# Performance work log

Measured on AMD Instinct MI355X. Metric: run time of the kernel, lower is better.

## Reference

```python
"""Hybrid decoder block (Hymba-style parallel head groups) over all positions.

Each layer:
  1. pre-RMSNorm -> ONE combined input projection whose columns are partitioned into
     [FoX q | FoX k | FoX v | FoX forget logits | RG-LRU input branch | RG-LRU gate branch]
     - head group A: forgetting attention (FoX), 8 heads x 128, QK-norm, logit bias
       c_t - c_s with c = cumsum(log sigmoid(forget logits)), causal, 128-query blocks
     - head group B: Griffin recurrent block, 1024 channels in 8 blocks of 128:
       width-4 causal depthwise conv -> RG-LRU (associative scan) -> * gelu(gate branch)
     per-group output RMSNorm (learned gains), concatenation, ONE output projection, residual add
  2. pre-RMSNorm -> cross-attention (4 heads x 128, QK-norm) into 256 memory tokens, residual add
  3. pre-RMSNorm -> dense SwiGLU FFN (hidden 5632), residual add

Inputs:  x (BATCH, SEQ, D_MODEL) f32, mem (BATCH, 256, D_MODEL) f32, per-layer parameters
         stacked along a leading DEPTH axis.
Output:  (BATCH, SEQ, D_MODEL)
"""
import math
import jax, jax.numpy as jnp
from jax import lax

D_MODEL = 2048
BATCH = 4
SEQ = 2048
DEPTH = 1

N_MEM = 256
HEAD_DIM = 128
FOX_HEADS = 8
FOX_W = FOX_HEADS * HEAD_DIM
LRU_W = D_MODEL - FOX_W
LRU_BLOCKS = 8
LRU_BLOCK = LRU_W // LRU_BLOCKS
LRU_C = 8.0
CONV_W = 4
MIX_W = FOX_W + LRU_W
IN_W = 3 * FOX_W + FOX_HEADS + 2 * LRU_W
XATT_HEADS = 4
XATT_W = XATT_HEADS * HEAD_DIM
FFN_HIDDEN = int(math.ceil((8 * D_MODEL / 3) / 256) * 256)
Q_BLOCK = 128
RMS_EPS = 1e-6

SPLITS = (FOX_W, 2 * FOX_W, 3 * FOX_W, 3 * FOX_W + FOX_HEADS, 3 * FOX_W + FOX_HEADS + LRU_W)


def rmsnorm(x, g):
    xf = x.astype(jnp.float32)
    y = xf * lax.rsqrt(jnp.mean(xf * xf, axis=-1, keepdims=True) + RMS_EPS)
    return (y * g.astype(jnp.float32)).astype(x.dtype)


def forgetting_attention(q, k, v, c):
    """q, k, v: (B, H, S, dh); c: (B, H, S) float32 cumulative log forget gates.
    logit[t, s] = q_t.k_s / sqrt(dh) + c_t - c_s for s <= t; swept over 128-query blocks."""
    B, H, S, dh = q.shape
    nb = S // Q_BLOCK
    scale = 1.0 / math.sqrt(dh)
    qb = q.reshape(B, H, nb, Q_BLOCK, dh).transpose(2, 0, 1, 3, 4)
    cb = c.reshape(B, H, nb, Q_BLOCK).transpose(2, 0, 1, 3)
    k_pos = jnp.arange(S)

    def one_block(args):
        q_i, c_i, i = args
        s = jnp.einsum('bhqd,bhkd->bhqk', q_i, k, preferred_element_type=jnp.float32) * scale
        s = s + c_i[..., None] - c[:, :, None, :]
        q_pos = i * Q_BLOCK + jnp.arange(Q_BLOCK)
        causal = k_pos[None, :] <= q_pos[:, None]
        s = jnp.where(causal, s, -jnp.inf)
        p = jax.nn.softmax(s, axis=-1)
        return jnp.einsum('bhqk,bhkd->bhqd', p.astype(v.dtype), v)

    o = lax.map(one_block, (qb, cb, jnp.arange(nb)))
    return o.transpose(1, 2, 0, 3, 4).reshape(B, H, S, dh)


def causal_depthwise_conv(u, w, b):
    """u: (B, S, C); w: (CONV_W, C), tap CONV_W-1 is the current position; b: (C,)."""
    S = u.shape[1]
    up = jnp.pad(u, ((0, 0), (CONV_W - 1, 0), (0, 0)))
    return b + sum(w[j] * up[:, j:j + S] for j in range(CONV_W))


def rg_lru(u, w_ra, b_ra, w_ri, b_ri, lam):
    """Real-gated linear recurrent unit. u: (B, S, LRU_W).
    r = sigmoid(blockdiag(W_a) u + b_a), i = sigmoid(blockdiag(W_x) u + b_x),
    log a = -LRU_C * r * softplus(-lam), h_t = a_t h_{t-1} + sqrt(1 - a_t^2) (i_t u_t)."""
    B, S, W = u.shape
    ub = u.reshape(B, S, LRU_BLOCKS, LRU_BLOCK)
    r = jax.nn.sigmoid(jnp.einsum('bsnc,ncd->bsnd', ub, w_ra).reshape(B, S, W) + b_ra)
    i = jax.nn.sigmoid(jnp.einsum('bsnc,ncd->bsnd', ub, w_ri).reshape(B, S, W) + b_ri)
    log_a = -LRU_C * r.astype(jnp.float32) * jax.nn.softplus(-lam.astype(jnp.float32))
    a = jnp.exp(log_a)
    b_in = jnp.sqrt(-jnp.expm1(2.0 * log_a)) * (i * u).astype(jnp.float32)

    def combine(left, right):
        a1, b1 = left
        a2, b2 = right
        return a1 * a2, a2 * b1 + b2

    _, h = lax.associative_scan(combine, (a, b_in), axis=1)
    return h.astype(u.dtype)


def setup_inputs(seed: int = 0) -> dict:
    key = jax.random.key(seed)
    ks = jax.random.split(key, 32)
    f32 = jnp.float32

    def nrm(k, shape, scale):
        return jax.random.normal(k, shape, f32) * scale

    def gain(k, shape):
        return 1.0 + 0.02 * jax.random.normal(k, shape, f32)

    L = DEPTH
    a_c = jax.random.uniform(ks[13], (L, LRU_W), f32, 0.9, 0.999)
    s_lam = a_c ** (1.0 / LRU_C)
    lam = jnp.log(s_lam) - jnp.log1p(-s_lam)
    return {
        "x": nrm(ks[0], (BATCH, SEQ, D_MODEL), 1.0),
        "mem": nrm(ks[1], (BATCH, N_MEM, D_MODEL), 1.0),
        "g_mix": gain(ks[2], (L, D_MODEL)),
        "w_in": nrm(ks[3], (L, D_MODEL, IN_W), D_MODEL ** -0.5),
        "b_f": jax.random.uniform(ks[4], (L, FOX_HEADS), f32, 3.0, 5.0),
        "g_q": gain(ks[5], (L, HEAD_DIM)),
        "g_k": gain(ks[6], (L, HEAD_DIM)),
        "conv_w": nrm(ks[7], (L, CONV_W, LRU_W), CONV_W ** -0.5),
        "conv_b": nrm(ks[8], (L, LRU_W), 0.02),
        "w_ra": nrm(ks[9], (L, LRU_BLOCKS, LRU_BLOCK, LRU_BLOCK), LRU_BLOCK ** -0.5),
        "b_ra": nrm(ks[10], (L, LRU_W), 0.02),
        "w_ri": nrm(ks[11], (L, LRU_BLOCKS, LRU_BLOCK, LRU_BLOCK), LRU_BLOCK ** -0.5),
        "b_ri": nrm(ks[12], (L, LRU_W), 0.02),
        "lam": lam,
        "g_fox_out": gain(ks[14], (L, FOX_W)),
        "g_lru_out": gain(ks[15], (L, LRU_W)),
        "w_out": nrm(ks[16], (L, MIX_W, D_MODEL), MIX_W ** -0.5),
        "g_xattn": gain(ks[17], (L, D_MODEL)),
        "g_mem": gain(ks[18], (L, D_MODEL)),
        "w_cq": nrm(ks[19], (L, D_MODEL, XATT_W), D_MODEL ** -0.5),
        "w_ckv": nrm(ks[20], (L, D_MODEL, 2 * XATT_W), D_MODEL ** -0.5),
        "g_cq": gain(ks[21], (L, HEAD_DIM)),
        "g_ck": gain(ks[22], (L, HEAD_DIM)),
        "w_co": nrm(ks[23], (L, XATT_W, D_MODEL), XATT_W ** -0.5),
        "g_ffn": gain(ks[24], (L, D_MODEL)),
        "w_gate_up": nrm(ks[25], (L, D_MODEL, 2 * FFN_HIDDEN), D_MODEL ** -0.5),
        "w_down": nrm(ks[26], (L, FFN_HIDDEN, D_MODEL), FFN_HIDDEN ** -0.5),
    }


def reference(x, mem, g_mix, w_in, b_f, g_q, g_k, conv_w, conv_b, w_ra, b_ra, w_ri, b_ri,
              lam, g_fox_out, g_lru_out, w_out, g_xattn, g_mem, w_cq, w_ckv, g_cq, g_ck,
              w_co, g_ffn, w_gate_up, w_down):
    B, S, _ = x.shape
    M = mem.shape[1]
    for l in range(DEPTH):
        h = rmsnorm(x, g_mix[l])
        proj = h @ w_in[l]
        q, k, v, f_logit, u, gate = jnp.split(proj, SPLITS, axis=-1)
        q = rmsnorm(q.reshape(B, S, FOX_HEADS, HEAD_DIM), g_q[l]).transpose(0, 2, 1, 3)
        k = rmsnorm(k.reshape(B, S, FOX_HEADS, HEAD_DIM), g_k[l]).transpose(0, 2, 1, 3)
        v = v.reshape(B, S, FOX_HEADS, HEAD_DIM).transpose(0, 2, 1, 3)
        log_f = jax.nn.log_sigmoid((f_logit + b_f[l]).astype(jnp.float32))
        c = lax.cumsum(log_f, axis=1).transpose(0, 2, 1)
        o_fox = forgetting_attention(q, k, v, c)
        o_fox = o_fox.transpose(0, 2, 1, 3).reshape(B, S, FOX_W)

        u = causal_depthwise_conv(u, conv_w[l], conv_b[l])
        y_lru = rg_lru(u, w_ra[l], b_ra[l], w_ri[l], b_ri[l], lam[l]) * jax.nn.gelu(gate)

        mix = jnp.concatenate([rmsnorm(o_fox, g_fox_out[l]), rmsnorm(y_lru, g_lru_out[l])], axis=-1)
        x = x + mix @ w_out[l]

        hq = rmsnorm(x, g_xattn[l])
        mn = rmsnorm(mem, g_mem[l])
        cq = rmsnorm((hq @ w_cq[l]).reshape(B, S, XATT_HEADS, HEAD_DIM), g_cq[l])
        ck, cv = jnp.split(mn @ w_ckv[l], 2, axis=-1)
        ck = rmsnorm(ck.reshape(B, M, XATT_HEADS, HEAD_DIM), g_ck[l])
        cv = cv.reshape(B, M, XATT_HEADS, HEAD_DIM)
        s = jnp.einsum('bshd,bmhd->bhsm', cq, ck, preferred_element_type=jnp.float32) / math.sqrt(HEAD_DIM)
        p = jax.nn.softmax(s, axis=-1)
        o_x = jnp.einsum('bhsm,bmhd->bshd', p.astype(cv.dtype), cv).reshape(B, S, XATT_W)
        x = x + o_x @ w_co[l]

        hf = rmsnorm(x, g_ffn[l])
        f_gate, f_up = jnp.split(hf @ w_gate_up[l], 2, axis=-1)
        x = x + (jax.nn.silu(f_gate) * f_up) @ w_down[l]
    return x
```

## Files before the change

### kernel.hip

```cpp
#include <hip/hip_runtime.h>
#include <hip/hip_bf16.h>
#include <hip/hip_cooperative_groups.h>
#include <cstdio>
#include <cstdint>
namespace cg = cooperative_groups;


template <int K> __device__ __forceinline__ float shx(float v) { static_assert(K < 32, "use sum32"); return __int_as_float(__builtin_amdgcn_ds_swizzle(__float_as_int(v), (K << 10) | 0x1f)); }
__device__ __forceinline__ float sum32(float v) { auto rr = __builtin_amdgcn_permlane32_swap(__float_as_uint(v), __float_as_uint(v), false, false); return __uint_as_float(rr[0]) + __uint_as_float(rr[1]); }
constexpr int WTAB_OFF = 147456 - 256, XBST_OFF = 147456 - 512;
__device__ __forceinline__ int hw_slot() { return (int)(__builtin_amdgcn_s_getreg((5 << 11) | 4) & 63u); }
__device__ __forceinline__ int my_tid() {
    const int slot = hw_slot();
    const int wave = __builtin_amdgcn_readfirstlane(*(volatile __attribute__((address_space(3))) int*)(unsigned)(WTAB_OFF + slot * 4));
    int l; asm volatile("v_mbcnt_lo_u32_b32 %0, -1, 0\n\tv_mbcnt_hi_u32_b32 %0, -1, %0" : "=v"(l));
    return wave * 64 + l;
}
namespace pg8 {
#define PG8_LAS __attribute__((address_space(3)))
typedef unsigned short bf16_t;
typedef short bf16x8 __attribute__((ext_vector_type(8)));
typedef float f32x4 __attribute__((ext_vector_type(4)));
typedef unsigned u32x4 __attribute__((ext_vector_type(4)));
constexpr int BM = 256, BK = 64, HALF = 128, HTB = HALF * BK * 2  , STAGE_BYTES = 8 * HTB, NXCD = 8, WGM = 8;

__host__ __device__ __forceinline__ int lds_byte(int r, int c) { const int st = (r >> 4) * 2 + (c >> 5), rr = r & 15, cc = c & 31, ob = rr * 64 + cc * 2; return st * 1024 + (ob ^ (((ob >> 9) & 1) << 5)); }
__host__ __device__ __forceinline__ void stage_rc(int b, int& R, int& C) { const int st = b / 1024, sb = b % 1024, swz = sb ^ (((sb >> 9) & 1) << 5); R = (st >> 1) * 16 + swz / 64; C = (st & 1) * 32 + (swz % 64) / 2; }
__host__ __device__ __forceinline__ int perm32(int rho) { const int n = rho >> 4, i = rho & 15; return 8 * (i >> 2) + 4 * n + (i & 3); }

struct Unit { int pm, pn; };
struct Gemm { const bf16_t* A; const bf16_t* Bt; int M, N, K, lda, ldb; };

struct StaticOrder {
    int nM, nN, nwg, G, c;
    __host__ __device__ void init(int M, int N, int G_, int c_) { nM = M / BM; nN = N / BM; nwg = nM * nN; G = G_; c = c_; }
    __host__ __device__ bool next(int i, Unit& u) const {
        const long L = (long)i * G + c; if (L >= nwg) return false;
        int wgid = (int)L; { const int q = nwg / NXCD, r = nwg % NXCD, xcd = wgid % NXCD, off = wgid / NXCD; wgid = (xcd < r ? xcd * (q + 1) : r * (q + 1) + (xcd - r) * q) + off; }
        const int nig = WGM * nN, gid = wgid / nig, fm = gid * WGM, gsz = (nM - fm) < WGM ? (nM - fm) : WGM;
        u.pm = fm + ((wgid % nig) % gsz); u.pn = (wgid % nig) / gsz; return true;
    }
    __device__ __forceinline__ void a_ready(const Unit&) const {}
    __device__ __forceinline__ void done(const Unit&) const {}
};

__device__ __forceinline__ unsigned cvt_pk_bf16(float lo, float hi) { unsigned r; asm volatile("v_cvt_pk_bf16_f32 %0, %1, %2" : "=v"(r) : "v"(lo), "v"(hi)); return r; }

typedef float f32x2 __attribute__((ext_vector_type(2)));
constexpr float RMS_EPS = 1e-6f;
struct OneUnit {
    __device__ __forceinline__ bool next(int i, Unit& u) const { if (i != 0) return false; u.pm = 0; u.pn = 0; return true; }
    __device__ __forceinline__ void a_ready(const Unit&) const {}
    __device__ __forceinline__ void done(const Unit&) const {}
};
struct OffsetOrder {
    StaticOrder S;
    __device__ __forceinline__ bool next(int i, Unit& u) const { return S.next(i, u); }
    __device__ __forceinline__ void a_ready(const Unit&) const {}
    __device__ __forceinline__ void done(const Unit&) const {}
};
__device__ __forceinline__ float fast_log1p(float x) { const float sr = x * (1.0f - x * (0.5f - x * (0.33333334f - x * (0.25f - x * (0.2f - x * 0.16666667f))))); return x < 0.0625f ? sr : __logf(1.0f + x); }
__device__ __forceinline__ float sigmoidf_(float x) { return __builtin_amdgcn_rcpf(1.0f + __expf(-x)); }
__device__ __forceinline__ float gelu_tanh(float x) { const float u = 0.7978845608028654f * (x + 0.044715f * x * x * x); return x * sigmoidf_(2.0f * u); }
__device__ __forceinline__ float sum_f(const float* p, int n4) { float s = 0.f; for (int i = 0; i < n4; ++i) { const f32x4 v = *(const f32x4*)(p + 4 * i); s += (v[0] + v[1]) + (v[2] + v[3]); } return s; }
__device__ __forceinline__ u32x4 pack8(const f32x4& a, const f32x4& b) { u32x4 w; w.x = cvt_pk_bf16(a[0], a[1]); w.y = cvt_pk_bf16(a[2], a[3]); w.z = cvt_pk_bf16(b[0], b[1]); w.w = cvt_pk_bf16(b[2], b[3]); return w; }

template <int ACT  >
__device__ __forceinline__ void store_tile(const f32x4 (&acc)[2][2][4][2], bf16_t* d0, bf16_t* d1, size_t ld, int wr, int wc, int fr, int fq) {
#pragma unroll
    for (int ai = 0; ai < 2; ++ai)
#pragma unroll
        for (int m = 0; m < 4; ++m) { const size_t ro = (size_t)(ai * HALF + wr * 64 + m * 16 + fr) * ld + wc * 32 + fq * 8;
#pragma unroll
            for (int bj = 0; bj < 2; ++bj) { f32x4 v0 = acc[ai][bj][m][0], v1 = acc[ai][bj][m][1];
                if (ACT == 1) {
#pragma unroll
                    for (int j = 0; j < 4; ++j) { v0[j] = gelu_tanh(v0[j]); v1[j] = gelu_tanh(v1[j]); } }
                *(u32x4*)((bj ? d1 : d0) + ro) = pack8(v0, v1); } }
}
template <bool ROWSCALE>
__device__ __forceinline__ void head_norm_store(const f32x4 (&acc)[2][2][4][2], const float (&rs)[2][4], const float* gain, bf16_t* d0, bf16_t* d1, PG8_LAS float* red, int wr, int wc, int fr, int fq) {
#pragma unroll
    for (int ai = 0; ai < 2; ++ai)
#pragma unroll
        for (int m = 0; m < 4; ++m)
#pragma unroll
            for (int bj = 0; bj < 2; ++bj) { float s = 0.f;
#pragma unroll
                for (int n = 0; n < 2; ++n) { f32x4 v = acc[ai][bj][m][n]; if (ROWSCALE) v = v * rs[ai][m]; s += (v[0] * v[0] + v[1] * v[1]) + (v[2] * v[2] + v[3] * v[3]); }
                s += shx<16>(s); s = sum32(s);
                if (fq == 0) red[((ai * HALF + wr * 64 + m * 16 + fr) * 2 + bj) * 4 + wc] = s; }
    asm volatile("s_waitcnt lgkmcnt(0)" ::: "memory"); __builtin_amdgcn_s_barrier(); asm volatile("" ::: "memory");
    const f32x4 g0 = *(const f32x4*)(gain + wc * 32 + fq * 8), g1 = *(const f32x4*)(gain + wc * 32 + fq * 8 + 4);
#pragma unroll
    for (int ai = 0; ai < 2; ++ai)
#pragma unroll
        for (int m = 0; m < 4; ++m) { const int rl = ai * HALF + wr * 64 + m * 16 + fr;
#pragma unroll
            for (int bj = 0; bj < 2; ++bj) { const PG8_LAS float* rp = red + (rl * 2 + bj) * 4;
                const float ss = (rp[0] + rp[1]) + (rp[2] + rp[3]);
                float sc = __builtin_amdgcn_rsqf(ss * (1.0f / 128.0f) + RMS_EPS); if (ROWSCALE) sc *= rs[ai][m];
                const f32x4 v0 = acc[ai][bj][m][0] * sc * g0, v1 = acc[ai][bj][m][1] * sc * g1;
                *(u32x4*)((bj ? d1 : d0) + (size_t)rl * 128 + wc * 32 + fq * 8) = pack8(v0, v1); } }
}

struct EpiIn {
    static constexpr bool PERM = true, AFTER_DRAIN = false, HAS_MID = false; int mid_t;
    bf16_t *Q, *Kh, *V, *U, *GG; float* LF; const float *g_q, *g_k, *b_f; PG8_LAS float* red;
    __device__ __forceinline__ void operator()(const f32x4 (&acc)[2][2][4][2], const Unit& u, int wr, int wc, int fr, int fq) const {
        asm volatile("" : "+v"(fr), "+v"(fq));
        const int pn = u.pn, row0 = u.pm * BM, b = row0 >> 11, s0 = row0 & 2047;
        if (pn < 12) {
            const int h0 = (pn & 3) * 2; bf16_t* const q_ = Q; bf16_t* const k_ = Kh; bf16_t* const v_ = V; const float* const gq_ = g_q; const float* const gk_ = g_k;
            bf16_t* base = pn < 4 ? q_ : (pn < 8 ? k_ : v_);
            bf16_t* d0 = base + ((size_t)(b * 8 + h0) * 2048 + s0) * 128; bf16_t* d1 = d0 + (size_t)2048 * 128;
            if (pn < 8) { float rs[2][4]; head_norm_store<false>(acc, rs, pn < 4 ? gq_ : gk_, d0, d1, red, wr, wc, fr, fq); }
            else store_tile<0>(acc, d0, d1, 128, wr, wc, fr, fq);
        } else if (pn < 16) { bf16_t* const u_ = U; bf16_t* d0 = u_ + (size_t)row0 * 1024 + (pn - 12) * 256; store_tile<0>(acc, d0, d0 + 128, 1024, wr, wc, fr, fq); }
        else if (pn < 20) { bf16_t* const g_ = GG; bf16_t* d0 = g_ + (size_t)row0 * 1024 + (pn - 16) * 256; store_tile<1>(acc, d0, d0 + 128, 1024, wr, wc, fr, fq); }
// ... 569 lines not shown
    for (int j = 0; j < 8; ++j) { v[j] = xr[64 * j]; s += (v[j].x * v[j].x + v[j].y * v[j].y) + (v[j].z * v[j].z + v[j].w * v[j].w); }
    const float rstd = 1.0f / sqrtf(wave_sum(s) * (1.f / DM) + EPS);
    GAS unsigned long long* o8 = (GAS unsigned long long*)orow + lane;
#pragma unroll
    for (int j = 0; j < 8; ++j) { const f32x4 gg = gr[64 * j]; o8[64 * j] = (unsigned long long)pk2(v[j].x * rstd * gg.x, v[j].y * rstd * gg.y) | ((unsigned long long)pk2(v[j].z * rstd * gg.z, v[j].w * rstd * gg.w) << 32); }
}

#define XB_TMO      128
#define XB_XCNT(j)  (256  + 64 * (j))
#define XB_XSUB(j)  (1280 + 64 * (j))
#define XB_XGEN(j)  (2304 + 64 * (j))
#define XB_TOP      3328
#define XB_TOPGEN   3392
#define XCD_BAR_WORDS 3456
#define XB_SPIN_CAP (1u << 18)

__device__ __forceinline__ unsigned xb_ld(unsigned* p)              { return __hip_atomic_load(p, __ATOMIC_RELAXED, __HIP_MEMORY_SCOPE_AGENT); }
__device__ __forceinline__ unsigned xb_add(unsigned* p, unsigned v) { return __hip_atomic_fetch_add(p, v, __ATOMIC_RELAXED, __HIP_MEMORY_SCOPE_AGENT); }
__device__ __forceinline__ unsigned xb_xcc_id() { return (unsigned)__builtin_amdgcn_s_getreg((3 << 11) | 20) & 0xFu; }
#define XB_SPIN(cond, bar) do { unsigned _sp = 0; while (cond) { __builtin_amdgcn_s_sleep(1); \
    if ((++_sp & 255u) == 0u) { if (xb_ld(&(bar)[XB_TMO])) break; if (_sp > XB_SPIN_CAP) { atomicAdd(&(bar)[XB_TMO], 1u); break; } } } } while (0)

struct XcdBarrier {
    unsigned* bar; unsigned x;
    volatile LAS unsigned* st;
};

__device__ __forceinline__ XcdBarrier xcd_barrier_post(unsigned* bar, volatile LAS unsigned* st) {
    XcdBarrier b; b.bar = bar; b.x = xb_xcc_id(); b.st = st;
    if (my_tid() == 0) (void)xb_add(&bar[XB_XCNT(b.x)], 1u);
    return b;
}
__device__ __forceinline__ void xcd_barrier_complete(unsigned* bar, unsigned x, unsigned& nloc, unsigned& nx) {
    const unsigned G = gridDim.x * gridDim.y * gridDim.z;
    unsigned sum, cnt, mine, sp = 0u;
    for (;;) {
        sum = 0u; cnt = 0u; mine = 0u;
#pragma unroll
        for (unsigned j = 0; j < 16; ++j) { const unsigned c = xb_ld(&bar[XB_XCNT(j)]); sum += c; cnt += (c > 0u) ? 1u : 0u; mine = (j == x) ? c : mine; }
        if (sum == G) break;
        __builtin_amdgcn_s_sleep(1);
        if ((++sp & 255u) == 0u) { if (xb_ld(&bar[XB_TMO])) break; if (sp > XB_SPIN_CAP) { atomicAdd(&bar[XB_TMO], 1u); break; } }
    }
    nloc = mine > 0u ? mine : 1u; nx = cnt > 0u ? cnt : 1u;
}

__device__ __forceinline__ void xcd_barrier(const XcdBarrier& b) {
    asm volatile("s_waitcnt vmcnt(0)" ::: "memory");
    __syncthreads();
    if (my_tid() == 0) {
        unsigned* bar = b.bar;
        __builtin_amdgcn_s_waitcnt(0);
        unsigned nloc = b.st[0], nx = b.st[1];
        if (nloc == 0u) { xcd_barrier_complete(bar, b.x, nloc, nx); b.st[0] = nloc; b.st[1] = nx; }
        const unsigned old = xb_add(&bar[XB_XSUB(b.x)], 1u);
        const unsigned gen = old / nloc;
        if (old + 1u == (gen + 1u) * nloc) {
            __builtin_amdgcn_fence(__ATOMIC_RELEASE, "agent");
            asm volatile("s_waitcnt vmcnt(0)" ::: "memory");
            const unsigned og = xb_add(&bar[XB_TOP], 1u);
            const unsigned tg = og / nx;
            if (og + 1u == (tg + 1u) * nx) xb_add(&bar[XB_TOPGEN], 1u);
            else XB_SPIN(xb_ld(&bar[XB_TOPGEN]) == tg, bar);
            __builtin_amdgcn_fence(__ATOMIC_ACQUIRE, "agent");
            xb_add(&bar[XB_XGEN(b.x)], 1u);
            asm volatile("s_waitcnt vmcnt(0)" ::: "memory");
        } else {
            XB_SPIN(xb_ld(&bar[XB_XGEN(b.x)]) == gen, bar);
            __builtin_amdgcn_fence(__ATOMIC_ACQUIRE, "agent");
            asm volatile("s_waitcnt vmcnt(0)" ::: "memory");
        }
    }
    __syncthreads();
}

struct Args { const float* in[27]; float* out; unsigned char* ws; };
enum { I_X = 0, I_MEM, I_GMIX, I_WIN, I_BF, I_GQ, I_GK, I_CONVW, I_CONVB, I_WRA, I_BRA, I_WRI, I_BRI, I_LAM, I_GFOX, I_GLRU, I_WOUT, I_GXATTN, I_GMEM, I_WCQ, I_WCKV, I_GCQ, I_GCK, I_WCO, I_GFFN, I_WGU, I_WDN };

constexpr int KB_D = DM / 64;
constexpr int I0 = (INWP / 32) * KB_D, I3 = (2 * XW / 32) * KB_D, I7 = 16 * 4 * 2, N_EARLY = I0 + I3 + I7;
constexpr int I1 = (DM / 32) * KB_D, I2 = (XW / 32) * KB_D, I4 = (DM / 32) * (XW / 64), I5 = (2 * FFN / 32) * KB_D, I6 = (DM / 32) * (FFN / 64), N_LATE = I1 + I2 + I4 + I5 + I6;
constexpr int N_LATE_P1 = I1 + I2 + I4 + 2560;
constexpr int N_LATE_P2 = N_LATE_P1 + 2440;
__device__ __forceinline__ void early_item(const Args& a, int r, LAS float* scr, int lane) {
    unsigned char* ws = a.ws;
    if (r < I0) { const int rg = r / KB_D, kb = r % KB_D, d = rg * 32; int src = d, nv = 32;
        if (d >= 3072 && d < 5120) src = d + 8; else if (d == 5120) { src = 3072; nv = 8; } else if (d > 5120) { src = 0; nv = 0; }
        transpose_item(a.in[I_WIN], INW, kb * 64, src, nv, nullptr, (bf16*)(ws + WS_WIN), DM, d, scr, lane); return; } r -= I0;
    if (r < I3) { const int rg = r / KB_D, kb = r % KB_D;
        transpose_item(a.in[I_WCKV], 2 * XW, kb * 64, rg * 32, 32, nullptr, (bf16*)(ws + WS_WCKV), DM, rg * 32, scr, lane); return; } r -= I3;
    { const int mtx = r >> 3, sub = r & 7, rg = sub >> 1, kb = sub & 1, n = mtx >> 1, which = mtx & 1;
        transpose_item((which ? a.in[I_WRI] : a.in[I_WRA]) + (size_t)n * 128 * 128, 128, kb * 64, rg * 32, 32, nullptr, (bf16*)(ws + WS_WLRU) + (size_t)(n * 256 + which * 128) * 128, 128, rg * 32, scr, lane); }
}
__device__ __forceinline__ void late_item(const Args& a, int r, LAS float* scr, int lane) {
    unsigned char* ws = a.ws;
    if (r < I1) { const int rg = r / KB_D, kb = r % KB_D; const float* ks = kb < 16 ? a.in[I_GFOX] : a.in[I_GLRU] - 1024;
        transpose_item(a.in[I_WOUT], DM, kb * 64, rg * 32, 32, ks, (bf16*)(ws + WS_WOUT), DM, rg * 32, scr, lane); return; } r -= I1;
    if (r < I2) { const int rg = r / KB_D, kb = r % KB_D;
        transpose_item(a.in[I_WCQ], XW, kb * 64, rg * 32, 32, a.in[I_GXATTN], (bf16*)(ws + WS_WCQ), DM, rg * 32, scr, lane); return; } r -= I2;
    if (r < I4) { const int rg = r / (XW / 64), kb = r % (XW / 64);
        transpose_item(a.in[I_WCO], DM, kb * 64, rg * 32, 32, nullptr, (bf16*)(ws + WS_WCO), XW, rg * 32, scr, lane); return; } r -= I4;
    if (r < I5) { const int rg = r / KB_D, kb = r % KB_D, d = rg * 32, tile = d >> 8, w = d & 255; const int src = w < 128 ? tile * 128 + w : FFN + tile * 128 + (w - 128);
        transpose_item(a.in[I_WGU], 2 * FFN, kb * 64, src, 32, a.in[I_GFFN], (bf16*)(ws + WS_WGU), DM, d, scr, lane); return; } r -= I5;
    { const int rg = r / (FFN / 64), kb = r % (FFN / 64);
        transpose_item(a.in[I_WDN], DM, kb * 64, rg * 32, 32, nullptr, (bf16*)(ws + WS_WDN), FFN, rg * 32, scr, lane); }
}
__device__ __forceinline__ void late_range(const Args& a, LAS unsigned char* lds, int lo, int hi, int w, int nw, int wave, int lane) {
    LAS float* scr = (LAS float*)(lds + wave * 16384);
    for (int it = lo + w; it < hi; it += nw) late_item(a, it, scr, lane);
}
__device__ __forceinline__ void p0_prologue(const Args& a, LAS unsigned char* lds, int wave, int lane, int G) {
    unsigned char* ws = a.ws;
    LAS float* scr = (LAS float*)(lds + wave * 16384);
    const int gw = blockIdx.x * NWAVES + wave, NGW = G * NWAVES;
    for (int it = gw; it < N_EARLY; it += NGW) early_item(a, it, scr, lane);
    if (G != 256) for (int it = gw; it < N_LATE; it += NGW) late_item(a, it, scr, lane);
    for (int m = gw; m < M + MMEM; m += NGW) {
        if (m < M) rms_row_to_bf16(a.in[I_X] + (size_t)m * DM, a.in[I_GMIX], (bf16*)(ws + WS_XN) + (size_t)m * DM, lane);
        else rms_row_to_bf16(a.in[I_MEM] + (size_t)(m - M) * DM, a.in[I_GMEM], (bf16*)(ws + WS_MN) + (size_t)(m - M) * DM, lane);
    }
}

__device__ __forceinline__ void conv_chunk(const bf16* U, bf16* UC, const float* cw, const float* cbias, int row0, int s0, int nblk, int tid) {
    asm volatile("" : "+v"(tid));
    const int c8 = nblk * 128 + (tid & 15) * 8;
    f32x4 w[4][2], bb[2];
#pragma unroll
    for (int j = 0; j < 4; ++j) { w[j][0] = *(const f32x4*)(cw + j * LRUW + c8); w[j][1] = *(const f32x4*)(cw + j * LRUW + c8 + 4); }
    bb[0] = *(const f32x4*)(cbias + c8); bb[1] = *(const f32x4*)(cbias + c8 + 4);
#pragma unroll 2
    for (int p = 0; p < 8; ++p) { const int rl = p * 32 + (tid >> 4), s = s0 + rl; const unsigned grow = (unsigned)(row0 + rl);
        f32x4 a0 = bb[0], a1 = bb[1];
#pragma unroll
        for (int j = 0; j < 4; ++j) { if (s - 3 + j >= 0) { const v4u uw = *(const v4u*)((const char*)U + ((grow - 3 + j) * LRUW + c8) * 2u);
            a0 += w[j][0] * (f32x4){bflo(uw.x), bfhi(uw.x), bflo(uw.y), bfhi(uw.y)}; a1 += w[j][1] * (f32x4){bflo(uw.z), bfhi(uw.z), bflo(uw.w), bfhi(uw.w)}; } }
        v4u o; o.x = pk2(a0.x, a0.y); o.y = pk2(a0.z, a0.w); o.z = pk2(a1.x, a1.y); o.w = pk2(a1.z, a1.w);
        *(v4u*)((char*)UC + (grow * LRUW + c8) * 2u) = o; }
}

__global__ void __launch_bounds__(NTHR, LB2) hymba_fwd(Args a) {
    extern __shared__ __attribute__((aligned(16))) unsigned char lds_raw[];
    cg::grid_group grid = cg::this_grid();
    LAS unsigned char* lds = (LAS unsigned char*)lds_raw;
    { const int t0 = threadIdx.x; if ((t0 & 63) == 0) *(volatile LAS int*)(lds + WTAB_OFF + hw_slot() * 4) = t0 >> 6;
      if (t0 < 2) *(volatile LAS unsigned*)(lds + XBST_OFF + t0 * 4) = 0u; }
    __syncthreads();
    const XcdBarrier xbar = xcd_barrier_post((unsigned*)a.ws, (volatile LAS unsigned*)(lds + XBST_OFF));
    const int G = gridDim.x, c = blockIdx.x;
#define WIN ((bf16*)(a.ws + WS_WIN))
#define WOUT ((bf16*)(a.ws + WS_WOUT))
#define WCQ ((bf16*)(a.ws + WS_WCQ))
#define WCKV ((bf16*)(a.ws + WS_WCKV))
#define WCO ((bf16*)(a.ws + WS_WCO))
#define WGU ((bf16*)(a.ws + WS_WGU))
#define WDN ((bf16*)(a.ws + WS_WDN))
#define WLRU ((bf16*)(a.ws + WS_WLRU))
#define XN ((bf16*)(a.ws + WS_XN))
#define MN ((bf16*)(a.ws + WS_MN))
#define Qh ((bf16*)(a.ws + WS_Q))
#define Kh ((bf16*)(a.ws + WS_K))
#define Vh ((bf16*)(a.ws + WS_V))
#define U ((bf16*)(a.ws + WS_U))
#define GG ((bf16*)(a.ws + WS_GG))
#define UC ((bf16*)(a.ws + WS_UC))
#define LF ((float*)(a.ws + WS_LF))
#define CK ((bf16*)(a.ws + WS_CK))
// ... 64 lines not shown
#pragma unroll 2
        for (int p = 0; p < 8; ++p) { const unsigned row = (unsigned)(pm * 256 + p * 32 + (tid >> 4)), o = (row * 1024u + c8) * 2u;
            const v4u hw = *(const v4u*)((const char*)HL + o), aw = *(const v4u*)((const char*)AC + o), gw = *(const v4u*)((const char*)GG + o);
            const f32x4 y0 = ((f32x4){bflo(hw.x), bfhi(hw.x), bflo(hw.y), bfhi(hw.y)} + (f32x4){bflo(aw.x), bfhi(aw.x), bflo(aw.y), bfhi(aw.y)} * hi0) * (f32x4){bflo(gw.x), bfhi(gw.x), bflo(gw.y), bfhi(gw.y)};
            const f32x4 y1 = ((f32x4){bflo(hw.z), bfhi(hw.z), bflo(hw.w), bfhi(hw.w)} + (f32x4){bflo(aw.z), bfhi(aw.z), bflo(aw.w), bfhi(aw.w)} * hi1) * (f32x4){bflo(gw.z), bfhi(gw.z), bflo(gw.w), bfhi(gw.w)};
            float ss = (y0.x * y0.x + y0.y * y0.y) + (y0.z * y0.z + y0.w * y0.w) + (y1.x * y1.x + y1.y * y1.y) + (y1.z * y1.z + y1.w * y1.w);
            v4u ow; ow.x = pk2(y0.x, y0.y); ow.y = pk2(y0.z, y0.w); ow.z = pk2(y1.x, y1.y); ow.w = pk2(y1.z, y1.w);
            *(v4u*)((char*)MIX + ((size_t)row * 2048 + 1024 + c8) * 2) = ow;
            ss += shx<1>(ss); ss += shx<2>(ss); ss += shx<4>(ss); ss += shx<8>(ss);
            if ((tid & 15) == 0) SSQL[row * 8 + nblk] = ss; } } }
#undef P2B_FIRST
#undef P2B_STRIDE
        { const int t2 = my_tid(); late_range(a, lds, N_LATE_P1, N_LATE_P2, (cL - 128) * NWAVES + (t2 >> 6), 128 * NWAVES, __builtin_amdgcn_readfirstlane(t2 >> 6), t2 & 63); } } }
    if (PH & 4) { int cF = c, tid = my_tid(); asm volatile("" : "+s"(cF)); const int lane = tid & 63, wave = __builtin_amdgcn_readfirstlane(tid >> 6);
      for (int L = cF; L < 128; L += G) {
        {
#if !defined(NO_FOX)
            const int it = L, bh = it >> 2, x = it & 3, b = bh >> 3, h = bh & 7;
            LAS float* cbl = (LAS float*)(lds + CB_OFF); LAS float* wsum = (LAS float*)(lds + WSUM_OFF);
            { const float* lf = LF + ((size_t)b * SEQ + tid * 4) * 8 + h;
              const float v0 = lf[0], v1 = lf[8], v2 = lf[16], v3 = lf[24]; const float t0 = v0, t1 = t0 + v1, t2 = t1 + v2, t3 = t2 + v3;
              wsum[tid] = t3; __syncthreads();
              for (int o = 1; o < 512; o <<= 1) { const float v = wsum[tid] + (tid >= o ? wsum[tid - o] : 0.f); __syncthreads(); wsum[tid] = v; __syncthreads(); }
              const float off = wsum[tid] - t3;
              const float ns = -1.0f / att::SCALE;
              *(LAS f32x4*)(cbl + tid * 4) = (f32x4){(off + t0) * ns, (off + t1) * ns, (off + t2) * ns, (off + t3) * ns};
              __syncthreads(); }
            typedef att::BlockRef<att::bf16, att::bf16> BR;
            BR cur, nxt;
            { const size_t hrow = (size_t)bh * SEQ;
              cur.Q = (const att::bf16*)Qh + (hrow + x * 256) * 128; cur.K = (const att::bf16*)Kh + hrow * 128; cur.V = (const att::bf16*)Vh + hrow * 128;
              cur.O = (att::bf16*)MIX + ((size_t)b * SEQ + x * 256) * 2048 + h * 128; cur.SS = FOX_SS; cur.P0 = x * 256;
              nxt = cur; const int d = (7 - 2 * x) * 256;
              nxt.Q += (size_t)d * 128; nxt.O += (size_t)d * 2048; nxt.SS += (size_t)d * 8; nxt.P0 += d; }
            att::Seam<att::bf16> S;
            att::causal_swa_prime<att::bf16, att::bf16>(cur, 1 << 20, (char*)lds_raw, S);
            for (int p = 0; p < 2; ++p) {
                att::causal_swa_block<att::bf16, att::bf16, 2048, FOX_HAS_SS>(cur, nxt, SEQ, 1 << 20, (char*)lds_raw, S, FOX_CB);
                cur = nxt; }
            VM_WAIT(); __syncthreads(); __builtin_amdgcn_fence(__ATOMIC_ACQUIRE, "agent");
            for (int p = 0; p < 16; ++p) { const int qb = (p < 8) ? x : 7 - x, rl = (p & 7) * 32 + (tid >> 4); const size_t trow = (size_t)b * SEQ + qb * 256 + rl;
                const v4u w = *(const v4u*)(MIX + trow * 2048 + h * 128 + (tid & 15) * 8);
                float ss = (bflo(w.x) * bflo(w.x) + bfhi(w.x) * bfhi(w.x)) + (bflo(w.y) * bflo(w.y) + bfhi(w.y) * bfhi(w.y)) + (bflo(w.z) * bflo(w.z) + bfhi(w.z) * bfhi(w.z)) + (bflo(w.w) * bflo(w.w) + bfhi(w.w) * bfhi(w.w));
                ss += shx<1>(ss); ss += shx<2>(ss); ss += shx<4>(ss); ss += shx<8>(ss);
                if ((tid & 15) == 0) SSQF[trow * 8 + h] = ss; }
            VM_WAIT(); __syncthreads();
#endif
        }
    } }
    GSYNC();
    }

    if (G != 256) {
#define P2B_FIRST c
#define P2B_STRIDE G
    { int tid = my_tid();
      for (int L = P2B_FIRST; L < 256; L += P2B_STRIDE) { const int pm = L >> 3, nblk = L & 7, j = pm & 7, c8 = nblk * 128 + (tid & 15) * 8;
        f32x4 hi0 = {0.f, 0.f, 0.f, 0.f}, hi1 = {0.f, 0.f, 0.f, 0.f};
        for (int i = 0; i < j; ++i) { const float* eh = ENDH + (pm - j + i) * 1024 + c8; const float* ea = ENDA + (pm - j + i) * 1024 + c8;
            hi0 = *(const f32x4*)ea * hi0 + *(const f32x4*)eh; hi1 = *(const f32x4*)(ea + 4) * hi1 + *(const f32x4*)(eh + 4); }
#pragma unroll 2
        for (int p = 0; p < 8; ++p) { const unsigned row = (unsigned)(pm * 256 + p * 32 + (tid >> 4)), o = (row * 1024u + c8) * 2u;
            const v4u hw = *(const v4u*)((const char*)HL + o), aw = *(const v4u*)((const char*)AC + o), gw = *(const v4u*)((const char*)GG + o);
            const f32x4 y0 = ((f32x4){bflo(hw.x), bfhi(hw.x), bflo(hw.y), bfhi(hw.y)} + (f32x4){bflo(aw.x), bfhi(aw.x), bflo(aw.y), bfhi(aw.y)} * hi0) * (f32x4){bflo(gw.x), bfhi(gw.x), bflo(gw.y), bfhi(gw.y)};
            const f32x4 y1 = ((f32x4){bflo(hw.z), bfhi(hw.z), bflo(hw.w), bfhi(hw.w)} + (f32x4){bflo(aw.z), bfhi(aw.z), bflo(aw.w), bfhi(aw.w)} * hi1) * (f32x4){bflo(gw.z), bfhi(gw.z), bflo(gw.w), bfhi(gw.w)};
            float ss = (y0.x * y0.x + y0.y * y0.y) + (y0.z * y0.z + y0.w * y0.w) + (y1.x * y1.x + y1.y * y1.y) + (y1.z * y1.z + y1.w * y1.w);
            v4u ow; ow.x = pk2(y0.x, y0.y); ow.y = pk2(y0.z, y0.w); ow.z = pk2(y1.x, y1.y); ow.w = pk2(y1.z, y1.w);
            *(v4u*)((char*)MIX + ((size_t)row * 2048 + 1024 + c8) * 2) = ow;
            ss += shx<1>(ss); ss += shx<2>(ss); ss += shx<4>(ss); ss += shx<8>(ss);
            if ((tid & 15) == 0) SSQL[row * 8 + nblk] = ss; } } }
#undef P2B_FIRST
#undef P2B_STRIDE
    GSYNC(); }

    for (int rep = 0; rep < 1 + ((REP >> 3) & 1); ++rep) {
    if (PH & 8) {
        pg8::Gemm g{MIX, WOUT, M, DM, DM, DM, DM}; pg8::StaticOrder S; S.init(M, DM, G, c);
        pg8::EpiRes<true> E{16, a.in[I_X], nullptr, nullptr, X1B, SSQ1, SSQF, SSQL};
        pg8::gemm_phase<pg8::EpiRes<true>, pg8::StaticOrder, true, true>(lds, g, S, E);
    }
    GSYNC();
    }

    for (int rep = 0; rep < 1 + ((REP >> 4) & 1); ++rep) {
    if (PH & 16) {
        pg8::Gemm g{X1B, WCQ, M, XW, DM, DM, DM}; pg8::StaticOrder S; S.init(M, XW, G, c);
        pg8::EpiCq E{0, CQ, a.in[I_GCQ], SSQ1, red};
        pg8::gemm_phase<pg8::EpiCq, pg8::StaticOrder, true, true>(lds, g, S, E);
        if (G == 256 && c >= 64) { const int t2 = my_tid(); late_range(a, lds, N_LATE_P2, N_LATE, (c - 64) * NWAVES + (t2 >> 6), 192 * NWAVES, __builtin_amdgcn_readfirstlane(t2 >> 6), t2 & 63); }
    }
    GSYNC();
    }

    for (int rep = 0; rep < 1 + ((REP >> 5) & 1); ++rep) {
    if (PH & 32) for (int L = c; L < 128; L += G) {
        const int bh = L >> 3, qb = L & 7, b = bh >> 2, h = bh & 3;
        att::BlockRef<att::bf16, att::bf16> r;
        r.Q = (const att::bf16*)CQ + ((size_t)bh * SEQ + qb * 256) * 128; r.K = (const att::bf16*)CK + (size_t)bh * NMEM * 128; r.V = (const att::bf16*)CV + (size_t)bh * NMEM * 128;
        r.O = (att::bf16*)OX + ((size_t)b * SEQ + qb * 256) * XW + h * 128; r.SS = nullptr; r.P0 = 1 << 16;
        att::Seam<att::bf16> S;
        att::causal_swa_prime<att::bf16, att::bf16>(r, 1 << 20, (char*)lds_raw, S);
        att::causal_swa_block<att::bf16, att::bf16, XW, false>(r, r, NMEM, 1 << 20, (char*)lds_raw, S, -1);
        VM_WAIT(); __syncthreads();
    }
    GSYNC();
    }

    for (int rep = 0; rep < 1 + ((REP >> 6) & 1); ++rep) {
    if (PH & 64) {
        pg8::Gemm g{OX, WCO, M, DM, XW, XW, XW}; pg8::StaticOrder S; S.init(M, DM, G, c);
        pg8::EpiRes<false> E{0, nullptr, X1B, nullptr, X2B, SSQ2, nullptr, nullptr};
        pg8::gemm_phase<pg8::EpiRes<false>, pg8::StaticOrder, true, true>(lds, g, S, E);
    }
    GSYNC();
    }

    for (int rep = 0; rep < 1 + ((REP >> 7) & 1); ++rep) {
    if (PH & 128) {
        pg8::Gemm g{X2B, WGU, M, 2 * FFN, DM, DM, DM}; pg8::StaticOrder S; S.init(M, 2 * FFN, G, c);
        pg8::EpiGu E{0, H, SSQ2, red};
        pg8::gemm_phase<pg8::EpiGu, pg8::StaticOrder, true, true>(lds, g, S, E);
    }
    GSYNC();
    }

    if (PH & 256) {
        pg8::Gemm g{H, WDN, M, DM, FFN, FFN, FFN}; pg8::StaticOrder S; S.init(M, DM, G, c);
        pg8::EpiRes<false> E{0, nullptr, X2B, a.out, nullptr, nullptr, nullptr, nullptr};
        pg8::gemm_phase<pg8::EpiRes<false>, pg8::StaticOrder, true, true>(lds, g, S, E);
    }
}

#undef WIN
#undef WOUT
#undef WCQ
#undef WCKV
#undef WCO
#undef WGU
#undef WDN
#undef WLRU
#undef XN
#undef MN
#undef Qh
#undef Kh
#undef Vh
#undef U
#undef GG
#undef UC
#undef LF
#undef CK
#undef CV
#undef MIX
#undef SSQF
#undef SSQL
#undef X1
#undef X1B
#undef SSQ1
#undef CQ
#undef OX
#undef X2B
#undef SSQ2
#undef H
#undef HL
#undef AC
#undef ENDH
#undef ENDA
#undef red
extern "C" void kernel_launch(void* const* d_in, const int* in_sizes, int n_in, void* d_out, int out_size, void* d_ws, size_t ws_size, hipStream_t stream) {
    static int grid = 0;
    if (grid == 0) {
        if (n_in != 27 || in_sizes[0] != M * DM || out_size != M * DM || ws_size < WS_END) { fprintf(stderr, "kernel_launch: unexpected shapes (n_in %d, in0 %d, out %d, ws %zu)\n", n_in, n_in > 0 ? in_sizes[0] : -1, out_size, ws_size); grid = -1; return; }
        int dev = 0, cus = 0, per_cu = 0;
        (void)hipGetDevice(&dev); (void)hipDeviceGetAttribute(&cus, hipDeviceAttributeMultiprocessorCount, dev);
        if (hipFuncSetAttribute((const void*)hymba_fwd, hipFuncAttributeMaxDynamicSharedMemorySize, LDS_BYTES) != hipSuccess) { fprintf(stderr, "kernel_launch: hipFuncSetAttribute failed\n"); grid = -1; return; }
        if (hipOccupancyMaxActiveBlocksPerMultiprocessor(&per_cu, (const void*)hymba_fwd, NTHR, LDS_BYTES) != hipSuccess || per_cu < 1) { fprintf(stderr, "kernel_launch: occupancy query says %d\n", per_cu); per_cu = 1; }
        (void)hipGetLastError();
        grid = cus * per_cu;
    }
    if (grid < 0) return;
    Args a{};
    for (int i = 0; i < 27; ++i) a.in[i] = (const float*)d_in[i];
    a.out = (float*)d_out; a.ws = (unsigned char*)d_ws;
    if (hipMemsetAsync(d_ws, 0, 16384, stream) != hipSuccess) { fprintf(stderr, "kernel_launch: memset of the barrier words failed\n"); return; }
    void* args[] = {&a};
    hipError_t e = hipLaunchCooperativeKernel((const void*)hymba_fwd, dim3(grid), dim3(NTHR), args, LDS_BYTES, stream);
    if (e != hipSuccess) fprintf(stderr, "cooperative launch failed: %s (grid %d)\n", hipGetErrorString(e), grid);
}
```

Baseline: 1.125 ms.

## Fuse cross-attention into the Q-projection phase with per-tile flags instead of grid sync

The cross-attention phase is merged into the cross-attention query GEMM phase, removing one grid-wide barrier. In the 256-group configuration, the 64 groups that compute each Q tile run one head right after the GEMM, then raise a flag. Groups 64-127 wait on that flag and run the second head. The remaining groups take a larger share of the late weight-transpose work. This trades a global barrier for point-to-point spin flags, which adds some imbalance risk and a bounded spin timeout that could be unsafe. The repetition loops for these phases are also dropped.

```diff
diff --git a/kernel.hip b/kernel.hip
--- a/kernel.hip
+++ b/kernel.hip
@@ -33,8 +33,8 @@
 
 struct StaticOrder {
     int nM, nN, nwg, G, c;
-    __host__ __device__ void init(int M, int N, int G_, int c_) { nM = M / BM; nN = N / BM; nwg = nM * nN; G = G_; c = c_; }
-    __host__ __device__ bool next(int i, Unit& u) const {
+    __host__ __device__ __forceinline__ void init(int M, int N, int G_, int c_) { nM = M / BM; nN = N / BM; nwg = nM * nN; G = G_; c = c_; }
+    __host__ __device__ __forceinline__ bool next(int i, Unit& u) const {
         const long L = (long)i * G + c; if (L >= nwg) return false;
         int wgid = (int)L; { const int q = nwg / NXCD, r = nwg % NXCD, xcd = wgid % NXCD, off = wgid / NXCD; wgid = (xcd < r ? xcd * (q + 1) : r * (q + 1) + (xcd - r) * q) + off; }
         const int nig = WGM * nN, gid = wgid / nig, fm = gid * WGM, gsz = (nM - fm) < WGM ? (nM - fm) : WGM;
@@ -770,6 +770,7 @@
 constexpr int I1 = (DM / 32) * KB_D, I2 = (XW / 32) * KB_D, I4 = (DM / 32) * (XW / 64), I5 = (2 * FFN / 32) * KB_D, I6 = (DM / 32) * (FFN / 64), N_LATE = I1 + I2 + I4 + I5 + I6;
 constexpr int N_LATE_P1 = I1 + I2 + I4 + 2560;
 constexpr int N_LATE_P2 = N_LATE_P1 + 2440;
+constexpr int N_LATE_P4A = N_LATE_P2 + 9000;
 __device__ __forceinline__ void early_item(const Args& a, int r, LAS float* scr, int lane) {
     unsigned char* ws = a.ws;
     if (r < I0) { const int rg = r / KB_D, kb = r % KB_D, d = rg * 32; int src = d, nv = 32;
@@ -1000,29 +1001,35 @@
     GSYNC();
     }
 
-    for (int rep = 0; rep < 1 + ((REP >> 4) & 1); ++rep) {
     if (PH & 16) {
         pg8::Gemm g{X1B, WCQ, M, XW, DM, DM, DM}; pg8::StaticOrder S; S.init(M, XW, G, c);
         pg8::EpiCq E{0, CQ, a.in[I_GCQ], SSQ1, red};
         pg8::gemm_phase<pg8::EpiCq, pg8::StaticOrder, true, true>(lds, g, S, E);
-        if (G == 256 && c >= 64) { const int t2 = my_tid(); late_range(a, lds, N_LATE_P2, N_LATE, (c - 64) * NWAVES + (t2 >> 6), 192 * NWAVES, __builtin_amdgcn_readfirstlane(t2 >> 6), t2 & 63); }
+        const bool fast = (G == 256);
+        if (fast && c >= 128) { const int t2 = my_tid(); late_range(a, lds, N_LATE_P2, N_LATE_P4A, (c - 128) * NWAVES + (t2 >> 6), 128 * NWAVES, __builtin_amdgcn_readfirstlane(t2 >> 6), t2 & 63); }
+        else if (fast && c >= 64) { const int t2 = my_tid(); late_range(a, lds, N_LATE_P4A, N_LATE, (c - 64) * NWAVES + (t2 >> 6), 64 * NWAVES, __builtin_amdgcn_readfirstlane(t2 >> 6), t2 & 63); }
+        pg8::StaticOrder Sx; Sx.init(M, XW, G, fast ? (c & 63) : c);
+        for (int i = 0; ; ++i) {
+            if (fast && (i > 0 || c >= 128)) break;
+            pg8::Unit u; if (!Sx.next(i, u)) break;
+            const int hfirst = 2 * u.pn + ((fast && c >= 64) ? 1 : 0), nh = fast ? 1 : 2;
+            VM_WAIT(); __syncthreads();
+            if (fast && my_tid() == 0) { unsigned* f = (unsigned*)(a.ws + 15616) + (c & 63);
+                if (c < 64) { __builtin_amdgcn_fence(__ATOMIC_RELEASE, "agent"); asm volatile("s_waitcnt vmcnt(0)" ::: "memory"); __hip_atomic_store(f, 1u, __ATOMIC_RELAXED, __HIP_MEMORY_SCOPE_AGENT); }
+                else { unsigned sp = 0; while (__hip_atomic_load(f, __ATOMIC_RELAXED, __HIP_MEMORY_SCOPE_AGENT) == 0u && ++sp < (1u << 22)) __builtin_amdgcn_s_sleep(1); } }
+            __syncthreads(); __builtin_amdgcn_fence(__ATOMIC_ACQUIRE, "agent"); asm volatile("s_waitcnt vmcnt(0)" ::: "memory");
+            const int b = u.pm >> 3, qb = u.pm & 7;
+            for (int hh = 0; hh < nh; ++hh) { const int h = hfirst + hh, bh = b * 4 + h;
+                att::BlockRef<att::bf16, att::bf16> r;
+                r.Q = (const att::bf16*)CQ + ((size_t)bh * SEQ + qb * 256) * 128; r.K = (const att::bf16*)CK + (size_t)bh * NMEM * 128; r.V = (const att::bf16*)CV + (size_t)bh * NMEM * 128;
+                r.O = (att::bf16*)OX + ((size_t)b * SEQ + qb * 256) * XW + h * 128; r.SS = nullptr; r.P0 = 1 << 16;
+                att::Seam<att::bf16> Sm;
+                att::causal_swa_prime<att::bf16, att::bf16>(r, 1 << 20, (char*)lds_raw, Sm);
+                att::causal_swa_block<att::bf16, att::bf16, XW, false>(r, r, NMEM, 1 << 20, (char*)lds_raw, Sm, -1);
+                VM_WAIT(); __syncthreads(); }
+        }
     }
     GSYNC();
-    }
-
-    for (int rep = 0; rep < 1 + ((REP >> 5) & 1); ++rep) {
-    if (PH & 32) for (int L = c; L < 128; L += G) {
-        const int bh = L >> 3, qb = L & 7, b = bh >> 2, h = bh & 3;
-        att::BlockRef<att::bf16, att::bf16> r;
-        r.Q = (const att::bf16*)CQ + ((size_t)bh * SEQ + qb * 256) * 128; r.K = (const att::bf16*)CK + (size_t)bh * NMEM * 128; r.V = (const att::bf16*)CV + (size_t)bh * NMEM * 128;
-        r.O = (att::bf16*)OX + ((size_t)b * SEQ + qb * 256) * XW + h * 128; r.SS = nullptr; r.P0 = 1 << 16;
-        att::Seam<att::bf16> S;
-        att::causal_swa_prime<att::bf16, att::bf16>(r, 1 << 20, (char*)lds_raw, S);
-        att::causal_swa_block<att::bf16, att::bf16, XW, false>(r, r, NMEM, 1 << 20, (char*)lds_raw, S, -1);
-        VM_WAIT(); __syncthreads();
-    }
-    GSYNC();
-    }
 
     for (int rep = 0; rep < 1 + ((REP >> 6) & 1); ++rep) {
     if (PH & 64) {
```

After: 1.125 ms. No clear change (-0.1%).
